# Kernel optimization log

Measured on AMD Instinct MI355X. Metric: run time of the kernel, lower is better.

Reference implementation:

```python
import math
import jax, jax.numpy as jnp
from jax import lax

D_MODEL = 1024
BATCH = 1
SEQ = 16384
DEPTH = 2

GRID_W = 64
CTX_LEN = 256
HEAD_DIM = 64
ROPE_THETA = 10000.0
ROPE_FREQS = HEAD_DIM // 4
Q_BLOCK = 128
RMS_EPS = 1e-6

CONV_W = D_MODEL // 2
GQA_HEADS = 8
KV_HEADS = 2
GQA_W = GQA_HEADS * HEAD_DIM
KV_W = KV_HEADS * HEAD_DIM
EV_IN = 3 * CONV_W + GQA_W + 2 * KV_W
EV_SPLITS = [CONV_W, 2 * CONV_W, 3 * CONV_W, 3 * CONV_W + GQA_W, 3 * CONV_W + GQA_W + KV_W]
EV_KV_OFF = 3 * CONV_W + GQA_W
EV_OUT = CONV_W + GQA_W

S5_W = D_MODEL // 2
S5_GROUP_CH = 16
S5_GROUPS = S5_W // S5_GROUP_CH
S5_STATE = 64
S5_DT_MIN = 1e-3
S5_DT_MAX = 1e-1
DIFF_HEADS = 4
DIFF_W = DIFF_HEADS * 2 * HEAD_DIM
OD_IN = S5_W + 3 * DIFF_W
OD_SPLITS = [S5_W, S5_W + DIFF_W, S5_W + 2 * DIFF_W]
OD_K_OFF = S5_W + DIFF_W
OD_OUT = S5_W + DIFF_W

D_FF = 2816

N_EVEN = (DEPTH + 1) // 2
N_ODD = DEPTH // 2
F32 = jnp.float32


def rmsnorm(x, g, eps=RMS_EPS):
    xf = x.astype(F32)
    y = xf * lax.rsqrt(jnp.mean(xf * xf, axis=-1, keepdims=True) + eps)
    return (y * g.astype(F32)).astype(x.dtype)


def modulate(x, g, shift, scale):
    return rmsnorm(x, g) * (1 + scale) + shift


def dwconv3(x, w):
    xp = jnp.pad(x, ((0, 0), (1, 1), (0, 0)))
    return xp[:, :-2] * w[0] + xp[:, 1:-1] * w[1] + xp[:, 2:] * w[2]


def rope_tables(rows):
    row = jnp.repeat(jnp.arange(rows, dtype=F32), GRID_W)
    col = jnp.tile(jnp.arange(GRID_W, dtype=F32), rows)
    inv = ROPE_THETA ** (-jnp.arange(ROPE_FREQS, dtype=F32) / ROPE_FREQS)
    ang = jnp.concatenate([row[:, None] * inv, col[:, None] * inv], axis=-1)
    return jnp.cos(ang), jnp.sin(ang)


def apply_rope(x, cos, sin):
    half = x.shape[-1] // 2
    bshape = (1, x.shape[1]) + (1,) * (x.ndim - 3) + (half,)
    cs = cos.reshape(bshape)
    sn = sin.reshape(bshape)
    xf = x.astype(F32).reshape(x.shape[:-1] + (half, 2))
    xe, xo = xf[..., 0], xf[..., 1]
    out = jnp.stack([xe * cs - xo * sn, xe * sn + xo * cs], axis=-1)
    return out.reshape(x.shape).astype(x.dtype)


def _blocks(x):
    b, l = x.shape[:2]
    return jnp.moveaxis(x.reshape((b, l // Q_BLOCK, Q_BLOCK) + x.shape[2:]), 1, 0)


def _unblocks(y):
    nb, b, qb = y.shape[:3]
    return jnp.moveaxis(y, 0, 1).reshape((b, nb * qb) + y.shape[3:])


def gqa_attention(q, k, v):
    b, l, h, d = q.shape
    kvh = k.shape[2]
    qg = q.reshape(b, l, kvh, h // kvh, d)
    scale = d ** -0.5

    def one_block(qb):
        s = jnp.einsum('bqkgd,bskd->bkgqs', qb, k).astype(F32) * scale
        p = jax.nn.softmax(s, axis=-1).astype(v.dtype)
        return jnp.einsum('bkgqs,bskd->bqkgd', p, v)

    o = _unblocks(lax.map(one_block, _blocks(qg)))
    return o.reshape(b, l, h * d)


def diff_attention(q, k, v, lam):
    scale = q.shape[-1] ** -0.5

    def one_block(qb):
        s = jnp.einsum('bqhcd,bshcd->bhcqs', qb, k).astype(F32) * scale
        p = jax.nn.softmax(s, axis=-1)
        a = (p[:, :, 0] - lam * p[:, :, 1]).astype(v.dtype)
        return jnp.einsum('bhqs,bshe->bqhe', a, v)

    return _unblocks(lax.map(one_block, _blocks(q)))


def s5_discretise(a_re, a_im, log_dt, b_re, b_im):
    dt = jnp.exp(log_dt)[:, None]
    mag = jnp.exp(a_re * dt)
    ab_re = mag * jnp.cos(a_im * dt)
    ab_im = mag * jnp.sin(a_im * dt)
    nr, ni = ab_re - 1.0, ab_im
    den = a_re * a_re + a_im * a_im
    cr = ((nr * a_re + ni * a_im) / den)[..., None]
    ci = ((ni * a_re - nr * a_im) / den)[..., None]
    bb_re = cr * b_re - ci * b_im
    bb_im = cr * b_im + ci * b_re
    return ab_re, ab_im, bb_re, bb_im


def _complex_affine_combine(e1, e2):
    a1r, a1i, b1r, b1i = e1
    a2r, a2i, b2r, b2i = e2
    return (a2r * a1r - a2i * a1i,
            a2r * a1i + a2i * a1r,
            a2r * b1r - a2i * b1i + b2r,
            a2r * b1i + a2i * b1r + b2i)


def s5_scan(bu_re, bu_im, ab_re, ab_im, h0, reverse):
    if h0 is not None:
        h0r, h0i = h0
        edge = -1 if reverse else 0
        bu_re = bu_re.at[:, edge].add(ab_re * h0r - ab_im * h0i)
        bu_im = bu_im.at[:, edge].add(ab_re * h0i + ab_im * h0r)
    a_re = jnp.broadcast_to(ab_re, bu_re.shape)
    a_im = jnp.broadcast_to(ab_im, bu_im.shape)
    _, _, hr, hi = lax.associative_scan(_complex_affine_combine, (a_re, a_im, bu_re, bu_im),
                                        reverse=reverse, axis=1)
    return hr, hi


def s5_input(ug, bb_re, bb_im):
    return (jnp.einsum('blgh,gph->blgp', ug, bb_re), jnp.einsum('blgh,gph->blgp', ug, bb_im))


def s5_readout(hr, hi, c_re, c_im):
    b, l, g, _ = hr.shape
    y = jnp.einsum('gcp,blgp->blgc', c_re, hr) - jnp.einsum('gcp,blgp->blgc', c_im, hi)
    return y.reshape(b, l, g * c_re.shape[1])


def s5_glu(y, u, d_skip, glu_w):
    z = jax.nn.gelu(y + d_skip.astype(F32) * u.astype(F32)).astype(u.dtype)
    val, gate = jnp.split(z @ glu_w, 2, axis=-1)
    return val * jax.nn.sigmoid(gate)


def s5_bidirectional(u, uc, a_re, a_im, log_dt, b_re, b_im, c_re, c_im, d_skip, glu_w, ctx_out):
    b, l, _ = u.shape
    ug = u.astype(F32).reshape(b, l, S5_GROUPS, S5_GROUP_CH)
    ucg = uc.astype(F32).reshape(b, uc.shape[1], S5_GROUPS, S5_GROUP_CH)
    ys, ycs = [], []
    for direction in range(2):
        rev = direction == 1
        ab_re, ab_im, bb_re, bb_im = s5_discretise(
            a_re[direction].astype(F32), a_im[direction].astype(F32), log_dt[direction].astype(F32),
            b_re[direction].astype(F32), b_im[direction].astype(F32))
        cr, ci = c_re[direction].astype(F32), c_im[direction].astype(F32)
        hcr, hci = s5_scan(*s5_input(ucg, bb_re, bb_im), ab_re, ab_im, None, rev)
        edge = 0 if rev else -1
        hr, hi = s5_scan(*s5_input(ug, bb_re, bb_im), ab_re, ab_im, (hcr[:, edge], hci[:, edge]), rev)
        ys.append(s5_readout(hr, hi, cr, ci))
        if ctx_out:
            ycs.append(s5_readout(hcr, hci, cr, ci))
    y = s5_glu(ys[0] + ys[1], u, d_skip, glu_w)
    yc = s5_glu(ycs[0] + ycs[1], uc, d_skip, glu_w) if ctx_out else None
    return y, yc


def conv_ffn(h, w_up, conv_w, conv_b, w_down):
    u = dwconv3(h @ w_up, conv_w) + conv_b
    a, g = jnp.split(u, 2, axis=-1)
    return (a * jax.nn.silu(g)) @ w_down


def mixer_conv_gqa(h, hc, w_in, conv_w, q_g, k_g, w_out, cos, sin, ctx_out):
    b, l, _ = h.shape
    cl = hc.shape[1]
    gb, gc, hv, q, k, v = jnp.split(h @ w_in, EV_SPLITS, axis=-1)
    y_conv = gb * dwconv3(gc * hv, conv_w)
    q = apply_rope(rmsnorm(q.reshape(b, l, GQA_HEADS, HEAD_DIM), q_g), cos, sin)
    k = apply_rope(rmsnorm(k.reshape(b, l, KV_HEADS, HEAD_DIM), k_g), cos, sin)
    v = v.reshape(b, l, KV_HEADS, HEAD_DIM)
    if ctx_out:
        cgb, cgc, chv, cq, ck, cv = jnp.split(hc @ w_in, EV_SPLITS, axis=-1)
    else:
        ck, cv = jnp.split(hc @ w_in[:, EV_KV_OFF:], [KV_W], axis=-1)
    kc = rmsnorm(ck.reshape(b, cl, KV_HEADS, HEAD_DIM), k_g)
    vc = cv.reshape(b, cl, KV_HEADS, HEAD_DIM)
    y_att = gqa_attention(q, jnp.concatenate([kc, k], axis=1), jnp.concatenate([vc, v], axis=1))
    y = jnp.concatenate([y_conv, y_att], axis=-1) @ w_out
    if not ctx_out:
        return y, None
    yc_conv = cgb * dwconv3(cgc * chv, conv_w)
    qc = rmsnorm(cq.reshape(b, cl, GQA_HEADS, HEAD_DIM), q_g)
    yc_att = gqa_attention(qc, kc, vc)
    yc = jnp.concatenate([yc_conv, yc_att], axis=-1) @ w_out
    return y, yc


def mixer_s5_diff(h, hc, w_in, a_re, a_im, log_dt, b_re, b_im, c_re, c_im, d_skip, glu_w,
                  lam_q1, lam_k1, lam_q2, lam_k2, subln_g, w_out, cos, sin, lam_init, ctx_out):
    b, l, _ = h.shape
    cl = hc.shape[1]
    u, q, k, v = jnp.split(h @ w_in, OD_SPLITS, axis=-1)
    if ctx_out:
        uc, qc, kc, vc = jnp.split(hc @ w_in, OD_SPLITS, axis=-1)
    else:
        uc = hc @ w_in[:, :S5_W]
        kc, vc = jnp.split(hc @ w_in[:, OD_K_OFF:], 2, axis=-1)
    y_s5, yc_s5 = s5_bidirectional(u, uc, a_re, a_im, log_dt, b_re, b_im, c_re, c_im, d_skip, glu_w, ctx_out)

    lam = (jnp.exp(jnp.sum(lam_q1.astype(F32) * lam_k1.astype(F32)))
           - jnp.exp(jnp.sum(lam_q2.astype(F32) * lam_k2.astype(F32))) + lam_init)
    q = apply_rope(q.reshape(b, l, DIFF_HEADS, 2, HEAD_DIM), cos, sin)
    k = apply_rope(k.reshape(b, l, DIFF_HEADS, 2, HEAD_DIM), cos, sin)
    v = v.reshape(b, l, DIFF_HEADS, 2 * HEAD_DIM)
    kc = kc.reshape(b, cl, DIFF_HEADS, 2, HEAD_DIM)
    vc = vc.reshape(b, cl, DIFF_HEADS, 2 * HEAD_DIM)
    o = diff_attention(q, jnp.concatenate([kc, k], axis=1), jnp.concatenate([vc, v], axis=1), lam)
    y_att = (rmsnorm(o, subln_g) * (1.0 - lam_init)).reshape(b, l, DIFF_W)
    y = jnp.concatenate([y_s5, y_att], axis=-1) @ w_out
    if not ctx_out:
        return y, None
    oc = diff_attention(qc.reshape(b, cl, DIFF_HEADS, 2, HEAD_DIM), kc, vc, lam)
    yc_att = (rmsnorm(oc, subln_g) * (1.0 - lam_init)).reshape(b, cl, DIFF_W)
    yc = jnp.concatenate([yc_s5, yc_att], axis=-1) @ w_out
    return y, yc


def setup_inputs(seed: int = 0) -> dict:
    key = jax.random.key(seed)
    ks = iter(jax.random.split(key, 40))

    def nrm(shape, std):
        return std * jax.random.normal(next(ks), shape, F32)

    def gain(shape):
        return 1.0 + nrm(shape, 0.02)

    d, ne, no = D_MODEL, N_EVEN, N_ODD
    p = {}
    p['x'] = nrm((BATCH, SEQ, d), 1.0)
    p['c'] = nrm((BATCH, d), 1.0)
    p['ctx'] = nrm((BATCH, CTX_LEN, d), 1.0)
# ... rest of the reference not shown
```

## Files before the change

kernel.hip:

```cpp
#include <hip/hip_runtime.h>
#include <hip/hip_cooperative_groups.h>
#include <stdint.h>
#include <stdio.h>
namespace cg = cooperative_groups;

#define DI __device__ __forceinline__
typedef unsigned short u16;
typedef short bf16x8 __attribute__((ext_vector_type(8)));
typedef float f32x16 __attribute__((ext_vector_type(16)));
typedef float f32x4 __attribute__((ext_vector_type(4)));
typedef __bf16 bf2_t __attribute__((ext_vector_type(2)));
typedef float f2_t __attribute__((ext_vector_type(2)));

constexpr int DM = 1024;
constexpr int LSEQ = 16384;
constexpr int CTXN = 256;
constexpr int MT = LSEQ + CTXN;
constexpr int DFF = 2816;
constexpr int NCHUNK = MT / 64;
constexpr int LDS_BYTES = 77824;
#ifndef REP_A
#define REP_A 1
#endif
#ifndef REP_G
// ... 16 lines not shown
DI unsigned pk2(float a, float b) { f2_t v = {a, b}; bf2_t r = __builtin_convertvector(v, bf2_t); return __builtin_bit_cast(unsigned, r); }
DI u16 f2bf(float a) { return (u16)(pk2(a, 0.f) & 0xffffu); }
DI float bflo(unsigned v) { return __uint_as_float(v << 16); }
DI float bfhi(unsigned v) { return __uint_as_float(v & 0xffff0000u); }
DI float bf2f(u16 v) { return __uint_as_float(((unsigned)v) << 16); }
DI size_t tidx(int col, int row, int nrows) { return ((size_t)(col >> 5) * nrows + row) * 32 + (col & 31); }
DI int crow(int i, int h) { return (i & 3) + 8 * (i >> 2) + 4 * h; }
DI float wsum(float v) {
  v += __shfl_xor(v, 32); v += __shfl_xor(v, 16); v += __shfl_xor(v, 8);
  v += __shfl_xor(v, 4); v += __shfl_xor(v, 2); v += __shfl_xor(v, 1); return v;
}
DI float hsum32(float v) {
  v += __shfl_xor(v, 16); v += __shfl_xor(v, 8); v += __shfl_xor(v, 4); v += __shfl_xor(v, 2); v += __shfl_xor(v, 1); return v;
}
DI float silu_f(float x) { return x / (1.f + __expf(-x)); }
DI float sigmoid_f(float x) { return 1.f / (1.f + __expf(-x)); }
DI float gelu_tanh(float x) {
  float a = 0.7978845608028654f * (x + 0.044715f * x * x * x);
  float t = 1.f - 2.f / (__expf(2.f * a) + 1.f);
  return 0.5f * x * (1.f + t);
}
#define MFMA32(a, b, c) __builtin_amdgcn_mfma_f32_32x32x16_bf16((a), (b), (c), 0, 0, 0)
#define MFMA16(a, b, c) __builtin_amdgcn_mfma_f32_16x16x32_bf16((a), (b), (c), 0, 0, 0)

struct Params {
  const float *x, *c, *ctx, *c_ctx, *mod_w, *mod_b, *norm_pre, *norm_post, *ffn_w_up, *ffn_conv_w, *ffn_conv_b, *ffn_w_down;
  const float *ev_w_in, *ev_conv_w, *ev_q_norm, *ev_k_norm, *ev_w_out;
  const float *od_w_in, *a_re, *a_im, *log_dt, *b_re, *b_im, *c_re, *c_im, *d_skip, *glu_w;
  const float *lam_q1, *lam_k1, *lam_q2, *lam_k2, *subln, *od_w_out;
  float* out;
  u16 *wt_in0, *wt_out0, *wt_up0, *wt_dn0, *wt_in1, *wt_glu, *wt_out1, *wt_up1, *wt_dn1;
  float* mod;
  float* xctx;
  float* s5s;
  u16* H;
  float* Y;
  u16* big;
  unsigned* bar;
  int ph_lo, ph_hi;
};

DI int perm_row(int kind, int n) {
  if (kind == 1) {
    if (n < DFF) return (n >> 6) * 128 + (n & 63);
    int m = n - DFF; return (m >> 6) * 128 + 64 + (m & 63);
  } else if (kind == 2) {
    if (n < 512) return (n >> 5) * 64 + (n & 31);
    int m = n - 512; return (m >> 5) * 64 + 32 + (m & 31);
  }
  return n;
}

DI void transpose_tile(const float* __restrict__ W, int K, int N, u16* __restrict__ Wt, int kind, int tile, float* sm) {
  const int nN = N >> 6;
  const int k0 = (tile / nN) * 64, n0 = (tile % nN) * 64;
  const int tid = threadIdx.x;
  for (int r = tid >> 6; r < 64; r += 4) sm[r * 65 + (tid & 63)] = W[(size_t)(k0 + r) * N + n0 + (tid & 63)];
  __syncthreads();
  const int kk = (tid & 31) * 2;
  for (int n = tid >> 5; n < 64; n += 8) {
    unsigned v = pk2(sm[kk * 65 + n], sm[(kk + 1) * 65 + n]);
    *(unsigned*)(Wt + tidx(k0 + kk, perm_row(kind, n0 + n), N)) = v;
  }
  __syncthreads();
}

DI void phase_prep_weights(const Params& p, char* smem) {
  float* sm = (float*)smem;
  const float* srcs[9] = {p.ev_w_in, p.ev_w_out, p.ffn_w_up, p.ffn_w_down, p.od_w_in, p.glu_w, p.od_w_out,
                          p.ffn_w_up + (size_t)DM * 2 * DFF, p.ffn_w_down + (size_t)DFF * DM};
  u16* dsts[9] = {p.wt_in0, p.wt_out0, p.wt_up0, p.wt_dn0, p.wt_in1, p.wt_glu, p.wt_out1, p.wt_up1, p.wt_dn1};
  const int Ks[9] = {1024, 1024, 1024, DFF, 1024, 512, 1024, 1024, DFF};
  const int Ns[9] = {2304, 1024, 2 * DFF, 1024, 2048, 1024, 1024, 2 * DFF, 1024};
  const int kinds[9] = {0, 0, 1, 0, 0, 2, 0, 1, 0};
  int total = 0;
#pragma unroll
  for (int i = 0; i < 9; ++i) total += (Ks[i] >> 6) * (Ns[i] >> 6);
  const int NMOD = 192;
  for (int t = blockIdx.x; t < NMOD + total; t += gridDim.x) {
    if (t < NMOD) {
      const int layer = t / 96, cgp = t % 96;
      const int tid = threadIdx.x, col = cgp * 64 + (tid & 63), kq = tid >> 6;
      const float* W = p.mod_w + (size_t)layer * DM * 6 * DM;
      float a0 = 0.f, a1 = 0.f;
      for (int k = kq * 256; k < kq * 256 + 256; ++k) {
        float w = W[(size_t)k * (6 * DM) + col];
        a0 += silu_f(p.c[k]) * w;
        a1 += silu_f(p.c_ctx[k]) * w;
      }
      sm[(kq * 64 + (tid & 63)) * 2] = a0;
      sm[(kq * 64 + (tid & 63)) * 2 + 1] = a1;
      __syncthreads();
      if (tid < 128) {
        int cc = tid & 63, which = tid >> 6;
        float s = 0.f;
        for (int q = 0; q < 4; ++q) s += sm[(q * 64 + cc) * 2 + which];
        int colo = cgp * 64 + cc;
        p.mod[(size_t)(layer * 2 + which) * 6 * DM + colo] = s + p.mod_b[layer * 6 * DM + colo];
      }
      __syncthreads();
    } else {
      int tt = t - NMOD;
#pragma unroll
      for (int i = 0; i < 9; ++i) {
        int cnt = (Ks[i] >> 6) * (Ns[i] >> 6);
        if (tt >= 0 && tt < cnt) transpose_tile(srcs[i], Ks[i], Ns[i], dsts[i], kinds[i], tt, sm);
        tt -= cnt;
      }
    }
  }
}

template <bool HAS_Y, bool HAS_H>
DI void phase_rows(const Params& p, int row0, int row1, const float* xin_ctx, const float* xin_lat,
                   float* xout_ctx, float* xout_lat, const float* Y, const float* modl  ,
                   int gate_idx, const float* gpost, const float* modh  , int shift_idx,
                   const float* gpre, u16* Hout) {
  const int lane = threadIdx.x & 63;
  const int wid = blockIdx.x * 4 + (threadIdx.x >> 6), nw = gridDim.x * 4;
  for (int row = row0 + wid; row < row1; row += nw) {
    const bool isc = row < CTXN;
    const float* xr = isc ? xin_ctx + (size_t)row * DM : xin_lat + (size_t)(row - CTXN) * DM;
    float4 xv[4];
#pragma unroll
    for (int j = 0; j < 4; ++j) xv[j] = *(const float4*)(xr + j * 256 + lane * 4);
    if (HAS_Y) {
      const float* yr = Y + (size_t)row * DM;
      const float* gt = modl + (size_t)(isc ? 6 : 0) * DM + gate_idx * DM;
      float4 yv[4];
      float ss = 0.f;
#pragma unroll
      for (int j = 0; j < 4; ++j) {
        yv[j] = *(const float4*)(yr + j * 256 + lane * 4);
        ss += yv[j].x * yv[j].x + yv[j].y * yv[j].y + yv[j].z * yv[j].z + yv[j].w * yv[j].w;
      }
      ss = wsum(ss);
      const float rinv = rsqrtf(ss * (1.f / DM) + 1e-6f);
      float* xo = isc ? xout_ctx + (size_t)row * DM : xout_lat + (size_t)(row - CTXN) * DM;
#pragma unroll
      for (int j = 0; j < 4; ++j) {
        float4 g = *(const float4*)(gpost + j * 256 + lane * 4);
        float4 gg = *(const float4*)(gt + j * 256 + lane * 4);
        xv[j].x += gg.x * (yv[j].x * rinv * g.x);
        xv[j].y += gg.y * (yv[j].y * rinv * g.y);
        xv[j].z += gg.z * (yv[j].z * rinv * g.z);
        xv[j].w += gg.w * (yv[j].w * rinv * g.w);
        *(float4*)(xo + j * 256 + lane * 4) = xv[j];
      }
    }
    if (HAS_H) {
      float ss = 0.f;
#pragma unroll
      for (int j = 0; j < 4; ++j) ss += xv[j].x * xv[j].x + xv[j].y * xv[j].y + xv[j].z * xv[j].z + xv[j].w * xv[j].w;
      ss = wsum(ss);
      const float rinv = rsqrtf(ss * (1.f / DM) + 1e-6f);
      const float* sh = modh + (size_t)(isc ? 6 : 0) * DM + shift_idx * DM;
      const float* sc = sh + DM;
#pragma unroll
      for (int j = 0; j < 4; ++j) {
        float4 g = *(const float4*)(gpre + j * 256 + lane * 4);
        float4 s1 = *(const float4*)(sh + j * 256 + lane * 4);
        float4 s2 = *(const float4*)(sc + j * 256 + lane * 4);
        float h0 = xv[j].x * rinv * g.x * (1.f + s2.x) + s1.x;
        float h1 = xv[j].y * rinv * g.y * (1.f + s2.y) + s1.y;
        float h2 = xv[j].z * rinv * g.z * (1.f + s2.z) + s1.z;
        float h3 = xv[j].w * rinv * g.w * (1.f + s2.w) + s1.w;
        uint2 o; o.x = pk2(h0, h1); o.y = pk2(h2, h3);
        *(uint2*)(Hout + tidx(j * 256 + lane * 4, row, MT)) = o;
      }
    }
  }
}

enum { EPI_SPLIT = 0, EPI_F32 = 1, EPI_GLU = 2, EPI_FFNUP = 3 };
struct GemmDesc {
  const u16* A; const u16* Bt; int lda; int K; int nN; int tm0; int nM;
  void* d0; void* d1; int ld0; int ld1; int split;
  const float* cw; const float* cb;
  const u16* zrow;
};

template <int MODE>
DI void gemm_tile(const GemmDesc& g, char* smem, int tmi, int tn) {
  const int tid = threadIdx.x, lane = tid & 63, w = tid >> 6, h = lane >> 5, l31 = lane & 31;
  const int wm = w >> 1, wn = w & 1;
  constexpr int ASZ = 256 * 64, BSZ = 128 * 64, STG = ASZ + BSZ;
  int seq_base = 0, seq_len = MT, vrow0 = tmi * 256;
  if (MODE == EPI_FFNUP) {
    if (tmi < 2) { seq_base = 0; seq_len = CTXN; vrow0 = 254 * tmi - 1; }
    else { seq_base = CTXN; seq_len = LSEQ; vrow0 = 254 * (tmi - 2) - 1; }
  }
  const int gkc = ((tid & 3) ^ ((tid >> 4) & 3)) * 8;
  const u16* arow[4];
  int astr[4];
#pragma unroll
  for (int j = 0; j < 4; ++j) {
    const int r = (tid >> 2) + 64 * j;
    if (MODE == EPI_FFNUP) {
      const int v = vrow0 + r;
      const bool ok = (v >= 0 && v < seq_len);
      arow[j] = ok ? g.A + (size_t)(seq_base + v) * 32 + gkc : g.zrow + gkc;
      astr[j] = ok ? MT * 32 : 0;
    } else {
      arow[j] = g.A + (size_t)(vrow0 + r) * 32 + gkc;
      astr[j] = MT * 32;
    }
  }
  const u16* brow[2];
#pragma unroll
  for (int j = 0; j < 2; ++j) brow[j] = g.Bt + (size_t)(tn * 128 + (tid >> 2) + 64 * j) * 32 + gkc;
  const int bstr = g.nN * 128 * 32;
  f32x16 acc[4][2];
#pragma unroll
  for (int a = 0; a < 4; ++a)
#pragma unroll
    for (int b = 0; b < 2; ++b)
#pragma unroll
      for (int i = 0; i < 16; ++i) acc[a][b][i] = 0.f;

  const int nk0 = g.K >> 5;
  const int nk = nk0 * KREP;
  char* dma_dst = smem + (w * 64) * 16;
#define G_DMA(kt_, stg) { char* d_ = dma_dst + (stg) * STG; const int kq_ = (KREP == 1) ? (kt_) : ((kt_) % nk0); \
    __builtin_amdgcn_global_load_lds((const unsigned*)(arow[0] + (size_t)(kq_) * astr[0]), (unsigned*)(d_), 16, 0, 0); \
    __builtin_amdgcn_global_load_lds((const unsigned*)(arow[1] + (size_t)(kq_) * astr[1]), (unsigned*)(d_ + 4096), 16, 0, 0); \
    __builtin_amdgcn_global_load_lds((const unsigned*)(arow[2] + (size_t)(kq_) * astr[2]), (unsigned*)(d_ + 8192), 16, 0, 0); \
    __builtin_amdgcn_global_load_lds((const unsigned*)(arow[3] + (size_t)(kq_) * astr[3]), (unsigned*)(d_ + 12288), 16, 0, 0); \
    __builtin_amdgcn_global_load_lds((const unsigned*)(brow[0] + (size_t)(kq_) * bstr), (unsigned*)(d_ + ASZ), 16, 0, 0); \
    __builtin_amdgcn_global_load_lds((const unsigned*)(brow[1] + (size_t)(kq_) * bstr), (unsigned*)(d_ + ASZ + 4096), 16, 0, 0); }
  const int sw = (l31 >> 2) & 3;
  const int aoff0 = (wm * 128 + l31) * 64 + ((h ^ sw) * 16);
  const int aoff1 = (wm * 128 + l31) * 64 + (((2 + h) ^ sw) * 16);
  const int boff0 = ASZ + (wn * 64 + l31) * 64 + ((h ^ sw) * 16);
  const int boff1 = ASZ + (wn * 64 + l31) * 64 + (((2 + h) ^ sw) * 16);
#define G_COMPUTE(stg) { const char* sb_ = smem + (stg) * STG; \
    _Pragma("unroll") for (int ks = 0; ks < 2; ++ks) { \
      bf16x8 af[4], bf[2]; \
      _Pragma("unroll") for (int mi = 0; mi < 4; ++mi) af[mi] = *(const bf16x8*)(sb_ + (ks ? aoff1 : aoff0) + mi * 32 * 64); \
      _Pragma("unroll") for (int ni = 0; ni < 2; ++ni) bf[ni] = *(const bf16x8*)(sb_ + (ks ? boff1 : boff0) + ni * 32 * 64); \
      _Pragma("unroll") for (int mi = 0; mi < 4; ++mi) \
        _Pragma("unroll") for (int ni = 0; ni < 2; ++ni) acc[mi][ni] = MFMA32(af[mi], bf[ni], acc[mi][ni]); \
    } }
#define RAW_BARRIER() { asm volatile("s_waitcnt lgkmcnt(0)" ::: "memory"); __builtin_amdgcn_s_barrier(); }
  G_DMA(0, 0);
  G_DMA(1, 1);
  int stg = 0;
#define SB_ __builtin_amdgcn_sched_barrier(0)
#define DMA1(ptr, off) __builtin_amdgcn_global_load_lds((const unsigned*)(ptr), (unsigned*)(d_ + (off)), 16, 0, 0)
  for (int kt = 0; kt < nk - 1; ++kt) {
    asm volatile("s_waitcnt vmcnt(6)" ::: "memory");
    RAW_BARRIER();
    const int s2 = (stg == 0) ? 2 : stg - 1;
    const int kn_ = (kt + 2 < nk) ? kt + 2 : nk - 1;
    const int kq_ = (KREP == 1) ? kn_ : (kn_ % nk0);
    char* d_ = dma_dst + s2 * STG;
    const char* sb_ = smem + stg * STG;
    bf16x8 af0[4], bf0[2], af1[4], bf1[2];
#pragma unroll
    for (int mi = 0; mi < 4; ++mi) af0[mi] = *(const bf16x8*)(sb_ + aoff0 + mi * 32 * 64);
#pragma unroll
    for (int ni = 0; ni < 2; ++ni) bf0[ni] = *(const bf16x8*)(sb_ + boff0 + ni * 32 * 64);
#pragma unroll
    for (int mi = 0; mi < 4; ++mi) af1[mi] = *(const bf16x8*)(sb_ + aoff1 + mi * 32 * 64);
#pragma unroll
    for (int ni = 0; ni < 2; ++ni) bf1[ni] = *(const bf16x8*)(sb_ + boff1 + ni * 32 * 64);
    SB_;
    acc[0][0] = MFMA32(af0[0], bf0[0], acc[0][0]); acc[0][1] = MFMA32(af0[0], bf0[1], acc[0][1]); SB_;
    DMA1(arow[0] + (size_t)kq_ * astr[0], 0); SB_;
    acc[1][0] = MFMA32(af0[1], bf0[0], acc[1][0]); acc[1][1] = MFMA32(af0[1], bf0[1], acc[1][1]); SB_;
    DMA1(arow[1] + (size_t)kq_ * astr[1], 4096); SB_;
    acc[2][0] = MFMA32(af0[2], bf0[0], acc[2][0]); acc[2][1] = MFMA32(af0[2], bf0[1], acc[2][1]); SB_;
    DMA1(arow[2] + (size_t)kq_ * astr[2], 8192); SB_;
    acc[3][0] = MFMA32(af0[3], bf0[0], acc[3][0]); acc[3][1] = MFMA32(af0[3], bf0[1], acc[3][1]); SB_;
    DMA1(arow[3] + (size_t)kq_ * astr[3], 12288); SB_;
    acc[0][0] = MFMA32(af1[0], bf1[0], acc[0][0]); acc[0][1] = MFMA32(af1[0], bf1[1], acc[0][1]); SB_;
    DMA1(brow[0] + (size_t)kq_ * bstr, ASZ); SB_;
    acc[1][0] = MFMA32(af1[1], bf1[0], acc[1][0]); acc[1][1] = MFMA32(af1[1], bf1[1], acc[1][1]); SB_;
    DMA1(brow[1] + (size_t)kq_ * bstr, ASZ + 4096); SB_;
    acc[2][0] = MFMA32(af1[2], bf1[0], acc[2][0]); acc[2][1] = MFMA32(af1[2], bf1[1], acc[2][1]);
    acc[3][0] = MFMA32(af1[3], bf1[0], acc[3][0]); acc[3][1] = MFMA32(af1[3], bf1[1], acc[3][1]);
    stg = (stg == 2) ? 0 : stg + 1;
  }
  asm volatile("s_waitcnt vmcnt(0)" ::: "memory");
  RAW_BARRIER();
  G_COMPUTE(stg);
  __syncthreads();
  if (KREP == 2) {
#pragma unroll
    for (int a = 0; a < 4; ++a)
#pragma unroll
      for (int b = 0; b < 2; ++b)
#pragma unroll
        for (int i = 0; i < 16; ++i) acc[a][b][i] *= 0.5f;
  }
  const int rbase = tmi * 256 + wm * 128;
  const int cbase = tn * 128 + wn * 64;
  char* wl = smem + w * 19456;
  if (MODE == EPI_F32) {
    float* dst = (float*)g.d0;
    float* lf = (float*)wl;
#pragma unroll
    for (int mi = 0; mi < 4; ++mi) {
#pragma unroll
      for (int ni = 0; ni < 2; ++ni)
#pragma unroll
        for (int i = 0; i < 16; ++i) lf[crow(i, h) * 68 + ni * 32 + l31] = acc[mi][ni][i];
#pragma unroll
      for (int it = 0; it < 8; ++it) {
        const int r = it * 4 + (lane >> 4), c4 = (lane & 15) * 4;
        float4 v = *(const float4*)(lf + r * 68 + c4);
        *(float4*)(dst + (size_t)(rbase + mi * 32 + r) * g.ld0 + cbase + c4) = v;
      }
    }
  } else if (MODE == EPI_SPLIT) {
    u16* dst; int ld, cc;
    if (cbase < g.split) { dst = (u16*)g.d0; ld = g.ld0; cc = cbase; } else { dst = (u16*)g.d1; ld = g.ld1; cc = cbase - g.split; }
    u16* lh = (u16*)wl;
#pragma unroll
    for (int mi = 0; mi < 4; ++mi) {
#pragma unroll
      for (int ni = 0; ni < 2; ++ni)
#pragma unroll
        for (int i = 0; i < 16; ++i) lh[crow(i, h) * 72 + ni * 32 + l31] = f2bf(acc[mi][ni][i]);
#pragma unroll
      for (int it = 0; it < 4; ++it) {
        const int r = it * 8 + (lane >> 3), c8 = (lane & 7) * 8;
        uint4 v = *(const uint4*)(lh + r * 72 + c8);
        *(uint4*)(dst + (size_t)(rbase + mi * 32 + r) * ld + cc + c8) = v;
      }
    }
  } else if (MODE == EPI_GLU) {
    u16* dst = (u16*)g.d0;
    const int col0 = (tn * 2 + wn) * 32;
    u16* lh = (u16*)wl;
#pragma unroll
    for (int mi = 0; mi < 4; ++mi) {
#pragma unroll
      for (int i = 0; i < 16; ++i) lh[crow(i, h) * 40 + l31] = f2bf(acc[mi][0][i] * sigmoid_f(acc[mi][1][i]));
#pragma unroll
      for (int it = 0; it < 2; ++it) {
        const int r = it * 16 + (lane >> 2), c8 = (lane & 3) * 8;
        uint4 v = *(const uint4*)(lh + r * 40 + c8);
        *(uint4*)(dst + tidx(col0 + c8, rbase + mi * 32 + r, MT)) = v;
      }
    }
  } else {
    u16* T = (u16*)smem;
#pragma unroll
    for (int mi = 0; mi < 4; ++mi)
#pragma unroll
      for (int ni = 0; ni < 2; ++ni)
#pragma unroll
        for (int i = 0; i < 16; ++i)
          T[(wm * 128 + mi * 32 + crow(i, h)) * 136 + wn * 64 + ni * 32 + l31] = f2bf(acc[mi][ni][i]);
    __syncthreads();
    {
      const int cg8 = (tid & 7) * 8, r0 = (tid >> 3) * 8;
      const int fa = tn * 64 + cg8, fg = DFF + fa;
      float wa[3][8], wg[3][8], ba[8], bg[8];
#pragma unroll
      for (int q = 0; q < 3; ++q)
#pragma unroll
        for (int e = 0; e < 8; e += 4) {
          float4 x = *(const float4*)(g.cw + q * 2 * DFF + fa + e); wa[q][e] = x.x; wa[q][e + 1] = x.y; wa[q][e + 2] = x.z; wa[q][e + 3] = x.w;
          float4 y = *(const float4*)(g.cw + q * 2 * DFF + fg + e); wg[q][e] = y.x; wg[q][e + 1] = y.y; wg[q][e + 2] = y.z; wg[q][e + 3] = y.w;
        }
#pragma unroll
      for (int e = 0; e < 8; e += 4) {
        float4 x = *(const float4*)(g.cb + fa + e); ba[e] = x.x; ba[e + 1] = x.y; ba[e + 2] = x.z; ba[e + 3] = x.w;
        float4 y = *(const float4*)(g.cb + fg + e); bg[e] = y.x; bg[e + 1] = y.y; bg[e + 2] = y.z; bg[e + 3] = y.w;
      }
      float ap[8], ac[8], an[8], gp[8], gc[8], gn[8];
      auto ld8 = [&](int r, int coff, float* o) {
        uint4 v = *(const uint4*)(T + r * 136 + coff);
        o[0] = bflo(v.x); o[1] = bfhi(v.x); o[2] = bflo(v.y); o[3] = bfhi(v.y); o[4] = bflo(v.z); o[5] = bfhi(v.z); o[6] = bflo(v.w); o[7] = bfhi(v.w);
      };
      const int rm1 = (r0 > 0) ? r0 - 1 : 0;
      ld8(rm1, cg8, ap); ld8(rm1, 64 + cg8, gp);
      ld8(r0, cg8, ac); ld8(r0, 64 + cg8, gc);
      u16* dst = (u16*)g.d0;
#pragma unroll
      for (int rr = 0; rr < 8; ++rr) {
        const int r = r0 + rr;
        const int rn = (r < 255) ? r + 1 : 255;
        ld8(rn, cg8, an); ld8(rn, 64 + cg8, gn);
        const int v = vrow0 + r;
        if (r >= 1 && r <= 254 && v < seq_len) {
          float o[8];
#pragma unroll
          for (int e = 0; e < 8; ++e) {
            const float av = wa[0][e] * ap[e] + wa[1][e] * ac[e] + wa[2][e] * an[e] + ba[e];
            const float gv = wg[0][e] * gp[e] + wg[1][e] * gc[e] + wg[2][e] * gn[e] + bg[e];
            o[e] = av * silu_f(gv);
          }
// ... 430 lines not shown
  }
}

DI unsigned gb_ld(unsigned* p) { return __hip_atomic_load(p, __ATOMIC_RELAXED, __HIP_MEMORY_SCOPE_AGENT); }
DI unsigned gb_add(unsigned* p, unsigned v) { return __hip_atomic_fetch_add(p, v, __ATOMIC_RELAXED, __HIP_MEMORY_SCOPE_AGENT); }
DI void grid_barrier(unsigned* bar, unsigned& epoch) {
  asm volatile("s_waitcnt vmcnt(0)" ::: "memory");
  __syncthreads();
  if (threadIdx.x == 0) {
    __builtin_amdgcn_fence(__ATOMIC_RELEASE, "agent");
    asm volatile("s_waitcnt vmcnt(0)" ::: "memory");
    const unsigned grp = blockIdx.x & 15u;
    const unsigned ngb = (gridDim.x + 15u - grp) >> 4;
    const unsigned old = gb_add(&bar[64 * (1 + grp)], 1u);
    if (old + 1u == (epoch + 1u) * ngb) {
      const unsigned ot = gb_add(&bar[64 * 17], 1u);
      if (ot + 1u == (epoch + 1u) * 16u) __hip_atomic_store(&bar[0], epoch + 1u, __ATOMIC_RELAXED, __HIP_MEMORY_SCOPE_AGENT);
    }
    while (gb_ld(&bar[0]) < epoch + 1u) __builtin_amdgcn_s_sleep(1);
    __builtin_amdgcn_fence(__ATOMIC_ACQUIRE, "agent");
    asm volatile("s_waitcnt vmcnt(0)" ::: "memory");
  }
  epoch++;
  __syncthreads();
}

__global__ void __launch_bounds__(256, 2) fwd_megakernel(Params p) {
  extern __shared__ __attribute__((aligned(16))) char smem[];
  cg::grid_group grid = cg::this_grid();
  const size_t RW = (size_t)MT * DM;
  u16* A2 = p.H;
  u16* Qb = (u16*)p.Y;
  u16* Kb = Qb + RW / 2;
  u16* Vt = Kb + RW / 2;
  const float* mod0 = p.mod;
  const float* mod1 = p.mod + 2 * 6 * DM;

  unsigned epoch = 0;
  if (p.ph_lo < 0) grid.sync();
#define PHASE_BEGIN(k) if ((k) >= p.ph_lo && (k) < p.ph_hi) { if ((k) > p.ph_lo) grid_barrier(p.bar, epoch);
#define PHASE_END }

  PHASE_BEGIN(0) for (int rep = 0; rep < REP_P; ++rep) phase_prep_weights(p, smem); PHASE_END

  PHASE_BEGIN(1)
    for (int rep = 0; rep < REP_O; ++rep) phase_rows<false, true>(p, 0, MT, p.ctx, p.x, nullptr, nullptr, nullptr, nullptr, 0, nullptr, mod0, 0, p.norm_pre, p.H);
  PHASE_END

  PHASE_BEGIN(2) {
    GemmDesc g{}; g.A = p.H; g.Bt = p.wt_in0; g.lda = DM; g.K = DM; g.nN = 18; g.tm0 = 0; g.nM = 65;
    g.d0 = p.big; g.ld0 = 1536; g.d1 = p.big + (size_t)MT * 1536; g.ld1 = 768; g.split = 1536;
    phase_gemm<EPI_SPLIT>(g, smem);
  } PHASE_END

  PHASE_BEGIN(3) {
    const u16* G = p.big; const u16* QKV = p.big + (size_t)MT * 1536;
    for (int rep = 0; rep < REP_O; ++rep) {
    qk_prep(QKV, 768, 0, 8, Qb, p.ev_q_norm, 0.125f * LOG2E, 0);
    qk_prep(QKV, 768, 512, 2, Kb, p.ev_k_norm, 1.f, 0);
    v_transpose(QKV, 768, 640, 128, Vt, smem);
    gated_conv(p, G, A2);
    }
  } PHASE_END

  PHASE_BEGIN(4) {
    const int w = threadIdx.x >> 6;
    const int nlat = 8 * 128, nctx = 8 * 2;
    for (int t0 = blockIdx.x; t0 < (nlat + nctx) * REP_A; t0 += gridDim.x) {
      const int t = t0 % (nlat + nctx);
      int head, q0, nkt;
      if (t < nlat) { head = t & 7; q0 = CTXN + (t >> 3) * 128; nkt = NCHUNK; }
      else { int tt = t - nlat; head = tt & 7; q0 = (tt >> 3) * 128; nkt = CTXN / 64; }
      attn_task<64, 1>(smem, Qb, Kb, Vt, head, 0, q0 + 32 * w, head >> 2, head >> 2, nkt, A2, 512 + head * 64, 0.f, 0.f, nullptr);
    }
  } PHASE_END

  PHASE_BEGIN(5) {
    GemmDesc g{}; g.A = A2; g.Bt = p.wt_out0; g.lda = DM; g.K = DM; g.nN = 8; g.tm0 = 0; g.nM = 65;
    g.d0 = p.Y; g.ld0 = DM;
    phase_gemm<EPI_F32>(g, smem);
  } PHASE_END

  PHASE_BEGIN(6)
    for (int rep = 0; rep < REP_O; ++rep) phase_rows<true, true>(p, 0, MT, p.ctx, p.x, p.xctx, p.out, p.Y, mod0, 2, p.norm_post, mod0, 3, p.norm_pre + DM, p.H);
  PHASE_END

  PHASE_BEGIN(7) {
    GemmDesc g{}; g.A = p.H; g.Bt = p.wt_up0; g.lda = DM; g.K = DM; g.nN = 44; g.tm0 = 0; g.nM = 67;
    g.d0 = p.big; g.cw = p.ffn_conv_w; g.cb = p.ffn_conv_b; g.zrow = (const u16*)(p.bar + 1536);
    phase_gemm<EPI_FFNUP>(g, smem);
  } PHASE_END

  PHASE_BEGIN(8) {
    GemmDesc g{}; g.A = p.big; g.Bt = p.wt_dn0; g.lda = DFF; g.K = DFF; g.nN = 8; g.tm0 = 0; g.nM = 65;
    g.d0 = p.Y; g.ld0 = DM;
    phase_gemm<EPI_F32>(g, smem);
  } PHASE_END

  PHASE_BEGIN(9)
    phase_rows<true, true>(p, 0, MT, p.xctx, p.out, p.xctx, p.out, p.Y, mod0, 5, p.norm_post + DM, mod1, 0, p.norm_pre + 2 * DM, p.H);
  PHASE_END

  u16* U1 = p.big;
  u16* QKV1 = p.big + (size_t)MT * 512;
  u16* Z = p.big + (size_t)MT * 2048;

  PHASE_BEGIN(10) {
    GemmDesc g{}; g.A = p.H; g.Bt = p.wt_in1; g.lda = DM; g.K = DM; g.nN = 16; g.tm0 = 0; g.nM = 65;
    g.d0 = U1; g.ld0 = 512; g.d1 = QKV1; g.ld1 = 1536; g.split = 512;
    phase_gemm<EPI_SPLIT>(g, smem);
  } PHASE_END

  PHASE_BEGIN(11) {
    for (int rep = 0; rep < REP_O; ++rep) {
    qk_prep(QKV1, 1536, 0, 8, Qb, nullptr, 0.125f * LOG2E, CTXN);
    qk_prep(QKV1, 1536, 512, 8, Kb, nullptr, 1.f, 0);
    v_transpose(QKV1, 1536, 1024, 512, Vt, smem);
    }
    for (int t0 = blockIdx.x; t0 < 16 * NCHUNK * REP_S; t0 += gridDim.x) { const int t = t0 % (16 * NCHUNK); s5_task<false>(p, smem, t & 15, t >> 4, U1, Z); }
  } PHASE_END

  PHASE_BEGIN(12) {
    s5_carry(p);
    float lam;
    {
      const int lane = threadIdx.x & 63;
      float s1 = wsum(p.lam_q1[lane] * p.lam_k1[lane]);
      float s2 = wsum(p.lam_q2[lane] * p.lam_k2[lane]);
      lam = expf(s1) - expf(s2) + 0.35550906759f;
    }
    const int w = threadIdx.x >> 6;
    for (int t0 = blockIdx.x; t0 < 4 * 256 * REP_A; t0 += gridDim.x) {
      const int t = t0 & 1023;
      const int head = t & 3, q0 = CTXN + (t >> 2) * 64;
      attn_task<128, 2>(smem, Qb, Kb, Vt, head * 2 + (w & 1), w & 1, q0 + 32 * (w >> 1), head * 2, head, NCHUNK, A2, 512 + head * 128,
                        lam, 0.35550906759f, p.subln);
    }
  } PHASE_END

  PHASE_BEGIN(13) {
    for (int t0 = blockIdx.x; t0 < 16 * (NCHUNK - 4) * REP_S; t0 += gridDim.x) { const int t = t0 % (16 * (NCHUNK - 4)); s5_task<true>(p, smem, t & 15, 4 + (t >> 4), U1, Z); }
  } PHASE_END

  PHASE_BEGIN(14) {
    GemmDesc g{}; g.A = Z; g.Bt = p.wt_glu; g.lda = 512; g.K = 512; g.nN = 8; g.tm0 = 1; g.nM = 64;
    g.d0 = A2; g.ld0 = DM;
    phase_gemm<EPI_GLU>(g, smem);
  } PHASE_END

  PHASE_BEGIN(15) {
    GemmDesc g{}; g.A = A2; g.Bt = p.wt_out1; g.lda = DM; g.K = DM; g.nN = 8; g.tm0 = 1; g.nM = 64;
    g.d0 = p.Y; g.ld0 = DM;
    phase_gemm<EPI_F32>(g, smem);
  } PHASE_END

  PHASE_BEGIN(16)
    phase_rows<true, true>(p, CTXN, MT, p.xctx, p.out, p.xctx, p.out, p.Y, mod1, 2, p.norm_post + 2 * DM, mod1, 3, p.norm_pre + 3 * DM, p.H);
  PHASE_END

  PHASE_BEGIN(17) {
    GemmDesc g{}; g.A = p.H; g.Bt = p.wt_up1; g.lda = DM; g.K = DM; g.nN = 44; g.tm0 = 2; g.nM = 65;
    g.d0 = p.big; g.cw = p.ffn_conv_w + 3 * 2 * DFF; g.cb = p.ffn_conv_b + 2 * DFF; g.zrow = (const u16*)(p.bar + 1536);
    phase_gemm<EPI_FFNUP>(g, smem);
  } PHASE_END

  PHASE_BEGIN(18) {
    GemmDesc g{}; g.A = p.big; g.Bt = p.wt_dn1; g.lda = DFF; g.K = DFF; g.nN = 8; g.tm0 = 1; g.nM = 64;
    g.d0 = p.Y; g.ld0 = DM;
    phase_gemm<EPI_F32>(g, smem);
  } PHASE_END

  PHASE_BEGIN(19)
    phase_rows<true, false>(p, CTXN, MT, p.xctx, p.out, p.xctx, p.out, p.Y, mod1, 5, p.norm_post + 3 * DM, nullptr, 0, nullptr, nullptr);
  PHASE_END
}

extern "C" void kernel_launch(void* const* d_in, const int* in_sizes, int n_in, void* d_out, int out_size, void* d_ws,
                              size_t ws_size, hipStream_t stream) {
  static int grid_blocks = 0;
  if (!grid_blocks) {
    hipFuncSetAttribute((const void*)fwd_megakernel, hipFuncAttributeMaxDynamicSharedMemorySize, LDS_BYTES);
    int dev = 0, cus = 0, per_cu = 0;
    hipGetDevice(&dev);
    hipDeviceGetAttribute(&cus, hipDeviceAttributeMultiprocessorCount, dev);
    hipOccupancyMaxActiveBlocksPerMultiprocessor(&per_cu, fwd_megakernel, 256, LDS_BYTES);
    if (per_cu > 2) per_cu = 2;
    grid_blocks = cus * per_cu;
  }
  Params p{};
  const float* const* in = (const float* const*)d_in;
  p.x = in[0]; p.c = in[1]; p.ctx = in[2]; p.c_ctx = in[3]; p.mod_w = in[4]; p.mod_b = in[5]; p.norm_pre = in[6]; p.norm_post = in[7];
  p.ffn_w_up = in[8]; p.ffn_conv_w = in[9]; p.ffn_conv_b = in[10]; p.ffn_w_down = in[11];
  p.ev_w_in = in[12]; p.ev_conv_w = in[13]; p.ev_q_norm = in[14]; p.ev_k_norm = in[15]; p.ev_w_out = in[16];
  p.od_w_in = in[17]; p.a_re = in[18]; p.a_im = in[19]; p.log_dt = in[20]; p.b_re = in[21]; p.b_im = in[22]; p.c_re = in[23]; p.c_im = in[24];
  p.d_skip = in[25]; p.glu_w = in[26]; p.lam_q1 = in[27]; p.lam_k1 = in[28]; p.lam_q2 = in[29]; p.lam_k2 = in[30]; p.subln = in[31]; p.od_w_out = in[32];
  p.out = (float*)d_out;
  char* ws = (char*)d_ws;
  size_t off = 0;
  auto take = [&](size_t bytes) { char* r = ws + off; off += (bytes + 255) & ~(size_t)255; return r; };
  p.wt_in0 = (u16*)take((size_t)2304 * 1024 * 2);
  p.wt_out0 = (u16*)take((size_t)1024 * 1024 * 2);
  p.wt_up0 = (u16*)take((size_t)2 * DFF * 1024 * 2);
  p.wt_dn0 = (u16*)take((size_t)1024 * DFF * 2);
  p.wt_in1 = (u16*)take((size_t)2048 * 1024 * 2);
  p.wt_glu = (u16*)take((size_t)1024 * 512 * 2);
  p.wt_out1 = (u16*)take((size_t)1024 * 1024 * 2);
  p.wt_up1 = (u16*)take((size_t)2 * DFF * 1024 * 2);
  p.wt_dn1 = (u16*)take((size_t)1024 * DFF * 2);
  p.mod = (float*)take((size_t)2 * 2 * 6 * DM * 4);
  p.xctx = (float*)take((size_t)CTXN * DM * 4);
  p.s5s = (float*)take((size_t)2 * 32 * NCHUNK * 64 * 8);
  p.H = (u16*)take((size_t)MT * DM * 2);
  p.Y = (float*)take((size_t)MT * DM * 4);
  p.big = (u16*)take((size_t)MT * DFF * 2);
  p.bar = (unsigned*)take(8192);
  p.ph_lo = 0; p.ph_hi = 20;
  if (off > ws_size) { fprintf(stderr, "workspace too small: need %zu have %zu\n", off, ws_size); }
  (void)hipMemsetAsync(p.bar, 0, 8192, stream);
  void* args[] = {&p};
  hipError_t e = hipLaunchCooperativeKernel((const void*)fwd_megakernel, dim3(grid_blocks), dim3(256), args, LDS_BYTES, stream);
  if (e != hipSuccess) fprintf(stderr, "cooperative launch failed: %s (grid %d)\n", hipGetErrorString(e), grid_blocks);
}
```

Baseline: 3.943 ms.

## Store mixer/FFN outputs as bf16 and restructure row-norm phase

The F32 GEMM epilogue now writes its outputs (Y) as bf16 instead of fp32, and the row-wise residual/RMSNorm phase reads them as bf16, roughly halving that intermediate traffic. The row phase is split into context and latent passes that hoist the gate, scale and shift products out of the row loop, and each wave handles two rows per iteration for more memory-level parallelism. The modulation precompute caches silu(c) in LDS and unrolls its weight loop. The cost is lower precision on Y before the post-norm, and more registers per wave.

```diff
diff --git a/kernel.hip b/kernel.hip
--- a/kernel.hip
+++ b/kernel.hip
@@ -122,11 +122,16 @@
       const int layer = t / 96, cgp = t % 96;
       const int tid = threadIdx.x, col = cgp * 64 + (tid & 63), kq = tid >> 6;
       const float* W = p.mod_w + (size_t)layer * DM * 6 * DM;
+      float* ssc = sm + 1024;
+      for (int k = tid; k < DM; k += 256) { ssc[k] = silu_f(p.c[k]); ssc[DM + k] = silu_f(p.c_ctx[k]); }
+      __syncthreads();
       float a0 = 0.f, a1 = 0.f;
-      for (int k = kq * 256; k < kq * 256 + 256; ++k) {
-        float w = W[(size_t)k * (6 * DM) + col];
-        a0 += silu_f(p.c[k]) * w;
-        a1 += silu_f(p.c_ctx[k]) * w;
+      const float* wp = W + (size_t)(kq * 256) * (6 * DM) + col;
+#pragma unroll 8
+      for (int k = 0; k < 256; ++k) {
+        const float w = wp[(size_t)k * (6 * DM)];
+        a0 += ssc[kq * 256 + k] * w;
+        a1 += ssc[DM + kq * 256 + k] * w;
       }
       sm[(kq * 64 + (tid & 63)) * 2] = a0;
       sm[(kq * 64 + (tid & 63)) * 2 + 1] = a1;
@@ -153,60 +158,92 @@
 
 template <bool HAS_Y, bool HAS_H>
 DI void phase_rows(const Params& p, int row0, int row1, const float* xin_ctx, const float* xin_lat,
-                   float* xout_ctx, float* xout_lat, const float* Y, const float* modl  ,
+                   float* xout_ctx, float* xout_lat, const u16* Y, const float* modl  ,
                    int gate_idx, const float* gpost, const float* modh  , int shift_idx,
                    const float* gpre, u16* Hout) {
   const int lane = threadIdx.x & 63;
   const int wid = blockIdx.x * 4 + (threadIdx.x >> 6), nw = gridDim.x * 4;
-  for (int row = row0 + wid; row < row1; row += nw) {
-    const bool isc = row < CTXN;
-    const float* xr = isc ? xin_ctx + (size_t)row * DM : xin_lat + (size_t)(row - CTXN) * DM;
-    float4 xv[4];
-#pragma unroll
-    for (int j = 0; j < 4; ++j) xv[j] = *(const float4*)(xr + j * 256 + lane * 4);
-    if (HAS_Y) {
-      const float* yr = Y + (size_t)row * DM;
-      const float* gt = modl + (size_t)(isc ? 6 : 0) * DM + gate_idx * DM;
-      float4 yv[4];
-      float ss = 0.f;
+#pragma unroll 1
+  for (int pass = 0; pass < 2; ++pass) {
+    const bool isc = pass == 0;
+    const int ra = isc ? row0 : max(row0, CTXN);
+    const int rb = isc ? min(row1, CTXN) : row1;
+    if (ra + wid >= rb) continue;
+    float4 va[4], vb[4], vc[4];
+#pragma unroll
+    for (int j = 0; j < 4; ++j) {
+      const int c = j * 256 + lane * 4;
+      if (HAS_Y) {
+        float4 g = *(const float4*)(gpost + c);
+        float4 gg = *(const float4*)(modl + (size_t)(isc ? 6 : 0) * DM + gate_idx * DM + c);
+        va[j] = make_float4(g.x * gg.x, g.y * gg.y, g.z * gg.z, g.w * gg.w);
+      }
+      if (HAS_H) {
+        const float* sh = modh + (size_t)(isc ? 6 : 0) * DM + shift_idx * DM;
+        float4 g = *(const float4*)(gpre + c);
+        float4 s1 = *(const float4*)(sh + c);
+        float4 s2 = *(const float4*)(sh + DM + c);
+        vb[j] = make_float4(g.x * (1.f + s2.x), g.y * (1.f + s2.y), g.z * (1.f + s2.z), g.w * (1.f + s2.w));
+        vc[j] = s1;
+      }
+    }
+    const float* xin = isc ? xin_ctx : xin_lat - (size_t)CTXN * DM;
+    float* xout = isc ? xout_ctx : xout_lat - (size_t)CTXN * DM;
+#pragma unroll 1
+    for (int row = ra + wid; row < rb; row += 2 * nw) {
+      const int rowB = row + nw;
+      const bool hasB = rowB < rb;
+      const int rB = hasB ? rowB : row;
+      float4 xa[4], xb[4], ya[4], yb[4];
 #pragma unroll
       for (int j = 0; j < 4; ++j) {
-        yv[j] = *(const float4*)(yr + j * 256 + lane * 4);
-        ss += yv[j].x * yv[j].x + yv[j].y * yv[j].y + yv[j].z * yv[j].z + yv[j].w * yv[j].w;
-      }
-      ss = wsum(ss);
-      const float rinv = rsqrtf(ss * (1.f / DM) + 1e-6f);
-      float* xo = isc ? xout_ctx + (size_t)row * DM : xout_lat + (size_t)(row - CTXN) * DM;
-#pragma unroll
-      for (int j = 0; j < 4; ++j) {
-        float4 g = *(const float4*)(gpost + j * 256 + lane * 4);
-        float4 gg = *(const float4*)(gt + j * 256 + lane * 4);
-        xv[j].x += gg.x * (yv[j].x * rinv * g.x);
-        xv[j].y += gg.y * (yv[j].y * rinv * g.y);
-        xv[j].z += gg.z * (yv[j].z * rinv * g.z);
-        xv[j].w += gg.w * (yv[j].w * rinv * g.w);
-        *(float4*)(xo + j * 256 + lane * 4) = xv[j];
-      }
-    }
-    if (HAS_H) {
-      float ss = 0.f;
-#pragma unroll
-      for (int j = 0; j < 4; ++j) ss += xv[j].x * xv[j].x + xv[j].y * xv[j].y + xv[j].z * xv[j].z + xv[j].w * xv[j].w;
-      ss = wsum(ss);
-      const float rinv = rsqrtf(ss * (1.f / DM) + 1e-6f);
-      const float* sh = modh + (size_t)(isc ? 6 : 0) * DM + shift_idx * DM;
-      const float* sc = sh + DM;
-#pragma unroll
-      for (int j = 0; j < 4; ++j) {
-        float4 g = *(const float4*)(gpre + j * 256 + lane * 4);
-        float4 s1 = *(const float4*)(sh + j * 256 + lane * 4);
-        float4 s2 = *(const float4*)(sc + j * 256 + lane * 4);
-        float h0 = xv[j].x * rinv * g.x * (1.f + s2.x) + s1.x;
-        float h1 = xv[j].y * rinv * g.y * (1.f + s2.y) + s1.y;
-        float h2 = xv[j].z * rinv * g.z * (1.f + s2.z) + s1.z;
-        float h3 = xv[j].w * rinv * g.w * (1.f + s2.w) + s1.w;
-        uint2 o; o.x = pk2(h0, h1); o.y = pk2(h2, h3);
-        *(uint2*)(Hout + tidx(j * 256 + lane * 4, row, MT)) = o;
+        xa[j] = *(const float4*)(xin + (size_t)row * DM + j * 256 + lane * 4);
+        xb[j] = *(const float4*)(xin + (size_t)rB * DM + j * 256 + lane * 4);
+        if (HAS_Y) {
+          const uint2 ua = *(const uint2*)(Y + (size_t)row * DM + j * 256 + lane * 4);
+          const uint2 ub = *(const uint2*)(Y + (size_t)rB * DM + j * 256 + lane * 4);
+          ya[j] = make_float4(bflo(ua.x), bfhi(ua.x), bflo(ua.y), bfhi(ua.y));
+          yb[j] = make_float4(bflo(ub.x), bfhi(ub.x), bflo(ub.y), bfhi(ub.y));
+        }
+      }
+      if (HAS_Y) {
+        float sa = 0.f, sb2 = 0.f;
+#pragma unroll
+        for (int j = 0; j < 4; ++j) {
+          sa += ya[j].x * ya[j].x + ya[j].y * ya[j].y + ya[j].z * ya[j].z + ya[j].w * ya[j].w;
+          sb2 += yb[j].x * yb[j].x + yb[j].y * yb[j].y + yb[j].z * yb[j].z + yb[j].w * yb[j].w;
+        }
+        sa = wsum(sa); sb2 = wsum(sb2);
+        const float ia = rsqrtf(sa * (1.f / DM) + 1e-6f), ib = rsqrtf(sb2 * (1.f / DM) + 1e-6f);
+#pragma unroll
+        for (int j = 0; j < 4; ++j) {
+          xa[j].x += va[j].x * (ya[j].x * ia); xa[j].y += va[j].y * (ya[j].y * ia); xa[j].z += va[j].z * (ya[j].z * ia); xa[j].w += va[j].w * (ya[j].w * ia);
+          xb[j].x += va[j].x * (yb[j].x * ib); xb[j].y += va[j].y * (yb[j].y * ib); xb[j].z += va[j].z * (yb[j].z * ib); xb[j].w += va[j].w * (yb[j].w * ib);
+          *(float4*)(xout + (size_t)row * DM + j * 256 + lane * 4) = xa[j];
+          if (hasB) *(float4*)(xout + (size_t)rowB * DM + j * 256 + lane * 4) = xb[j];
+        }
+      }
+      if (HAS_H) {
+        float sa = 0.f, sb2 = 0.f;
+#pragma unroll
+        for (int j = 0; j < 4; ++j) {
+          sa += xa[j].x * xa[j].x + xa[j].y * xa[j].y + xa[j].z * xa[j].z + xa[j].w * xa[j].w;
+          sb2 += xb[j].x * xb[j].x + xb[j].y * xb[j].y + xb[j].z * xb[j].z + xb[j].w * xb[j].w;
+        }
+        sa = wsum(sa); sb2 = wsum(sb2);
+        const float ia = rsqrtf(sa * (1.f / DM) + 1e-6f), ib = rsqrtf(sb2 * (1.f / DM) + 1e-6f);
+#pragma unroll
+        for (int j = 0; j < 4; ++j) {
+          uint2 o;
+          o.x = pk2(xa[j].x * ia * vb[j].x + vc[j].x, xa[j].y * ia * vb[j].y + vc[j].y);
+          o.y = pk2(xa[j].z * ia * vb[j].z + vc[j].z, xa[j].w * ia * vb[j].w + vc[j].w);
+          *(uint2*)(Hout + tidx(j * 256 + lane * 4, row, MT)) = o;
+          if (hasB) {
+            o.x = pk2(xb[j].x * ib * vb[j].x + vc[j].x, xb[j].y * ib * vb[j].y + vc[j].y);
+            o.y = pk2(xb[j].z * ib * vb[j].z + vc[j].z, xb[j].w * ib * vb[j].w + vc[j].w);
+            *(uint2*)(Hout + tidx(j * 256 + lane * 4, rowB, MT)) = o;
+          }
+        }
       }
     }
   }
@@ -337,19 +374,19 @@
   const int cbase = tn * 128 + wn * 64;
   char* wl = smem + w * 19456;
   if (MODE == EPI_F32) {
-    float* dst = (float*)g.d0;
-    float* lf = (float*)wl;
+    u16* dst = (u16*)g.d0;
+    u16* lh = (u16*)wl;
 #pragma unroll
     for (int mi = 0; mi < 4; ++mi) {
 #pragma unroll
       for (int ni = 0; ni < 2; ++ni)
 #pragma unroll
-        for (int i = 0; i < 16; ++i) lf[crow(i, h) * 68 + ni * 32 + l31] = acc[mi][ni][i];
-#pragma unroll
-      for (int it = 0; it < 8; ++it) {
-        const int r = it * 4 + (lane >> 4), c4 = (lane & 15) * 4;
-        float4 v = *(const float4*)(lf + r * 68 + c4);
-        *(float4*)(dst + (size_t)(rbase + mi * 32 + r) * g.ld0 + cbase + c4) = v;
+        for (int i = 0; i < 16; ++i) lh[crow(i, h) * 72 + ni * 32 + l31] = f2bf(acc[mi][ni][i]);
+#pragma unroll
+      for (int it = 0; it < 4; ++it) {
+        const int r = it * 8 + (lane >> 3), c8 = (lane & 7) * 8;
+        uint4 v = *(const uint4*)(lh + r * 72 + c8);
+        *(uint4*)(dst + (size_t)(rbase + mi * 32 + r) * g.ld0 + cbase + c8) = v;
       }
     }
   } else if (MODE == EPI_SPLIT) {
@@ -946,7 +983,7 @@
   } PHASE_END
 
   PHASE_BEGIN(6)
-    for (int rep = 0; rep < REP_O; ++rep) phase_rows<true, true>(p, 0, MT, p.ctx, p.x, p.xctx, p.out, p.Y, mod0, 2, p.norm_post, mod0, 3, p.norm_pre + DM, p.H);
+    for (int rep = 0; rep < REP_O; ++rep) phase_rows<true, true>(p, 0, MT, p.ctx, p.x, p.xctx, p.out, (const u16*)p.Y, mod0, 2, p.norm_post, mod0, 3, p.norm_pre + DM, p.H);
   PHASE_END
 
   PHASE_BEGIN(7) {
@@ -962,7 +999,7 @@
   } PHASE_END
 
   PHASE_BEGIN(9)
-    phase_rows<true, true>(p, 0, MT, p.xctx, p.out, p.xctx, p.out, p.Y, mod0, 5, p.norm_post + DM, mod1, 0, p.norm_pre + 2 * DM, p.H);
+    phase_rows<true, true>(p, 0, MT, p.xctx, p.out, p.xctx, p.out, (const u16*)p.Y, mod0, 5, p.norm_post + DM, mod1, 0, p.norm_pre + 2 * DM, p.H);
   PHASE_END
 
   u16* U1 = p.big;
@@ -1019,7 +1056,7 @@
   } PHASE_END
 
   PHASE_BEGIN(16)
-    phase_rows<true, true>(p, CTXN, MT, p.xctx, p.out, p.xctx, p.out, p.Y, mod1, 2, p.norm_post + 2 * DM, mod1, 3, p.norm_pre + 3 * DM, p.H);
+    phase_rows<true, true>(p, CTXN, MT, p.xctx, p.out, p.xctx, p.out, (const u16*)p.Y, mod1, 2, p.norm_post + 2 * DM, mod1, 3, p.norm_pre + 3 * DM, p.H);
   PHASE_END
 
   PHASE_BEGIN(17) {
@@ -1035,7 +1072,7 @@
   } PHASE_END
 
   PHASE_BEGIN(19)
-    phase_rows<true, false>(p, CTXN, MT, p.xctx, p.out, p.xctx, p.out, p.Y, mod1, 5, p.norm_post + 3 * DM, nullptr, 0, nullptr, nullptr);
+    phase_rows<true, false>(p, CTXN, MT, p.xctx, p.out, p.xctx, p.out, (const u16*)p.Y, mod1, 5, p.norm_post + 3 * DM, nullptr, 0, nullptr, nullptr);
   PHASE_END
 }
 
```

New measurement: 3.831 ms. 2.8% less time.
